# Optimization experiments

Measured on AMD Instinct MI355X. Metric: run time of the kernel, lower is better.

Reference implementation:

```python
"""Two layers of a causal hybrid decoder trunk with parallel head groups (Hymba-style).

Each layer:
  x -> x + W_out · concat[ A(h), B(h), C(h) ],  h = RMSNorm(x)
  x -> x + SwiGLU(RMSNorm(x))
where ONE combined input projection W_in produces every column consumed by the three mixers:
  A: chunked causal spatial-gating MLP (gMLP SGU, 128-position chunks, per-group 128x128 lower-triangular W_s)
  B: gated DeltaNet (short causal conv on q/k/v, L2-normed q/k, per-head decay, delta rule, chunked WY form)
  C: LongNet-style dilated sliding-window attention, branches (128,1),(512,4),(2048,16), keys gathered by stride,
     QK-norm, ALiBi, branch outputs combined by their softmax denominators.
Input  x: (BATCH, SEQ, D_MODEL) float32.  Output: (BATCH, SEQ, D_MODEL).
"""
import jax, jax.numpy as jnp
from jax import lax
import numpy as np

D_MODEL = 2048
BATCH = 8
SEQ = 2048
DEPTH = 2

HEAD_DIM = 128
A_GROUPS = 4
A_WIDTH = A_GROUPS * HEAD_DIM
A_CHUNK = 128
B_HEADS = 6
B_WIDTH = B_HEADS * HEAD_DIM
B_CONV = 4
B_CHUNK = 64
C_HEADS = 6
C_WIDTH = C_HEADS * HEAD_DIM
C_BRANCHES = ((128, 1), (512, 4), (2048, 16))
C_BLOCK = 128
MIX_WIDTH = A_WIDTH + B_WIDTH + C_WIDTH
FFN_HIDDEN = -(-8 * D_MODEL // (3 * 256)) * 256
IN_SIZES = (A_WIDTH, A_WIDTH,
            B_WIDTH, B_WIDTH, B_WIDTH, B_WIDTH, B_HEADS, B_HEADS,
            C_WIDTH, C_WIDTH, C_WIDTH)
IN_TOTAL = sum(IN_SIZES)
EPS = 1e-6


def rms_norm(x, g):
    xf = x.astype(jnp.float32)
    y = xf * lax.rsqrt(jnp.mean(xf * xf, axis=-1, keepdims=True) + EPS)
    return (y * g.astype(jnp.float32)).astype(x.dtype)


def l2_norm(x):
    return x * lax.rsqrt(jnp.sum(x * x, axis=-1, keepdims=True) + EPS)


def chunked_spatial_gating(u, v, sgu_g, w_s, b_s):
    bsz, s, _ = u.shape
    nc = s // A_CHUNK
    u = jax.nn.gelu(u)
    v = rms_norm(jax.nn.gelu(v).reshape(bsz, s, A_GROUPS, HEAD_DIM), sgu_g)
    v = v.reshape(bsz, nc, A_CHUNK, A_GROUPS, HEAD_DIM)
    causal = jnp.tril(jnp.ones((A_CHUNK, A_CHUNK), dtype=bool))
    w = jnp.where(causal[None], w_s, jnp.zeros_like(w_s)).astype(v.dtype)
    z = jnp.einsum('gij,bcjgd->bcigd', w, v) + b_s.T.astype(v.dtype)[None, None, :, :, None]
    return u * z.reshape(bsz, s, A_WIDTH)


def causal_depthwise_conv(x, w):
    k = w.shape[0]
    s = x.shape[1]
    xp = jnp.pad(x, ((0, 0), (k - 1, 0), (0, 0)))
    return sum(xp[:, j:j + s] * w[j].astype(x.dtype) for j in range(k))


def gated_delta_net(q, k, v, gate, beta_logit, a, conv_w, a_log, dt_bias, o_norm_g):
    bsz, s, _ = q.shape
    f32 = jnp.float32
    qkv = jax.nn.silu(causal_depthwise_conv(jnp.concatenate([q, k, v], axis=-1), conv_w))
    q, k, v = jnp.split(qkv, 3, axis=-1)
    to_heads = lambda t: t.reshape(bsz, s, B_HEADS, HEAD_DIM).transpose(0, 2, 1, 3).astype(f32)
    q = l2_norm(to_heads(q)) * (HEAD_DIM ** -0.5)
    k = l2_norm(to_heads(k))
    v = to_heads(v)
    beta = jax.nn.sigmoid(beta_logit.astype(f32)).transpose(0, 2, 1)
    g = (-jnp.exp(a_log.astype(f32))[None, None, :]
         * jax.nn.softplus(a.astype(f32) + dt_bias.astype(f32)[None, None, :])).transpose(0, 2, 1)
    nc = s // B_CHUNK
    chunk = lambda t: t.reshape(t.shape[:2] + (nc, B_CHUNK) + t.shape[3:])
    q, k, v, beta, g = map(chunk, (q, k, v, beta, g))
    g = jnp.cumsum(g, axis=-1)
    causal = jnp.tril(jnp.ones((B_CHUNK, B_CHUNK), dtype=bool))
    strict = jnp.tril(jnp.ones((B_CHUNK, B_CHUNK), dtype=bool), -1)
    gdiff = g[..., :, None] - g[..., None, :]
    decay_mat = jnp.exp(jnp.where(causal, gdiff, -jnp.inf))
    k_beta = k * beta[..., None]
    a_mat = jnp.einsum('bhnid,bhnjd->bhnij', k_beta, k) * jnp.where(strict, decay_mat, 0.0)
    m = a_mat + jnp.eye(B_CHUNK, dtype=f32)
    rhs = jnp.concatenate([v * beta[..., None], k_beta * jnp.exp(g)[..., None]], axis=-1)
    sol = lax.linalg.triangular_solve(m, rhs, left_side=True, lower=True, unit_diagonal=True)
    u_vals, w_keys = jnp.split(sol, 2, axis=-1)
    attn_intra = jnp.einsum('bhnid,bhnjd->bhnij', q, k) * decay_mat

    def step(state, xs):
        q_c, k_c, u_c, w_c, g_c, attn_c = xs
        v_new = u_c - jnp.einsum('bhik,bhkv->bhiv', w_c, state)
        o_c = (jnp.einsum('bhik,bhkv->bhiv', q_c * jnp.exp(g_c)[..., None], state)
               + jnp.einsum('bhij,bhjv->bhiv', attn_c, v_new))
        g_last = g_c[..., -1:]
        state = (state * jnp.exp(g_last)[..., None]
                 + jnp.einsum('bhik,bhiv->bhkv', k_c * jnp.exp(g_last - g_c)[..., None], v_new))
        return state, o_c

    xs = tuple(jnp.moveaxis(t, 2, 0) for t in (q, k, u_vals, w_keys, g, attn_intra))
    state0 = jnp.zeros((bsz, B_HEADS, HEAD_DIM, HEAD_DIM), f32)
    _, o = lax.scan(step, state0, xs)
    o = jnp.moveaxis(o, 0, 2).reshape(bsz, B_HEADS, s, HEAD_DIM).transpose(0, 2, 1, 3)
    gate = gate.reshape(bsz, s, B_HEADS, HEAD_DIM)
    y = rms_norm(o, o_norm_g) * jax.nn.silu(gate.astype(f32))
    return y.astype(gate.dtype).reshape(bsz, s, B_WIDTH)


def dilated_branch(q, k, v, slopes, window, dilation):
    bsz, s, h, hd = q.shape
    span = window // dilation
    seg = s // dilation
    nb = -(-seg // C_BLOCK)
    lp = nb * C_BLOCK

    def to_blocks(t):
        t = t.reshape(bsz, seg, dilation, h, hd)
        t = jnp.pad(t, ((0, 0), (0, lp - seg), (0, 0), (0, 0), (0, 0)))
        return t.reshape(bsz, nb, C_BLOCK, dilation, h, hd)

    qb, kb, vb = map(to_blocks, (q, k, v))
    prev = lambda t: jnp.pad(t, ((0, 0), (1, 0), (0, 0), (0, 0), (0, 0), (0, 0)))[:, :-1]
    kb = jnp.concatenate([prev(kb), kb], axis=2)
    vb = jnp.concatenate([prev(vb), vb], axis=2)
    scores = jnp.einsum('bnqrhd,bnkrhd->bnrhqk', qb, kb).astype(jnp.float32) * (hd ** -0.5)
    qi = jnp.arange(C_BLOCK)[:, None]
    kj = jnp.arange(2 * C_BLOCK)[None, :]
    delta = C_BLOCK + qi - kj
    in_band = (delta >= 0) & (delta <= span)
    key_exists = (jnp.arange(nb)[:, None, None] > 0) | (kj >= C_BLOCK)[None]
    mask = in_band[None] & key_exists
    bias = -slopes[:, None, None] * (delta * dilation).astype(jnp.float32)[None]
    sc = jnp.where(mask[None, :, None, None], scores + bias[None, None, None], -jnp.inf)
    mx = jnp.max(sc, axis=-1, keepdims=True)
    p = jnp.exp(sc - mx)
    den = jnp.sum(p, axis=-1, keepdims=True)
    out = jnp.einsum('bnrhqk,bnkrhd->bnqrhd', (p / den).astype(v.dtype), vb)
    lse = (mx + jnp.log(den))[..., 0]
    out = out.reshape(bsz, lp, dilation, h, hd)[:, :seg].reshape(bsz, s, h, hd)
    lse = lse.transpose(0, 1, 4, 2, 3).reshape(bsz, lp, dilation, h)[:, :seg].reshape(bsz, s, h)
    return out, lse


def dilated_attention(q, k, v, q_g, k_g, slopes):
    bsz, s, _ = q.shape
    to_heads = lambda t: t.reshape(bsz, s, C_HEADS, HEAD_DIM)
    q = rms_norm(to_heads(q), q_g)
    k = rms_norm(to_heads(k), k_g)
    v = to_heads(v)
    outs, lses = zip(*(dilated_branch(q, k, v, slopes, w, r) for (w, r) in C_BRANCHES))
    wts = jax.nn.softmax(jnp.stack(lses, axis=0), axis=0)
    out = jnp.sum(wts[..., None] * jnp.stack(outs, axis=0).astype(jnp.float32), axis=0)
    return out.astype(v.dtype).reshape(bsz, s, C_WIDTH)


def setup_inputs(seed: int = 0) -> dict:
    key = jax.random.key(seed)
    ks = jax.random.split(key, 16)
    f32 = jnp.float32
    nrm = lambda k, shape, scale: jax.random.normal(k, shape, f32) * scale
    gain = lambda k, shape: 1.0 + 0.02 * jax.random.normal(k, shape, f32)
    dt = jnp.exp(jax.random.uniform(ks[7], (DEPTH, B_HEADS), f32, np.log(1e-3), np.log(1e-1)))
    return {
        "x": jax.random.normal(ks[0], (BATCH, SEQ, D_MODEL), f32),
        "norm1_g": gain(ks[1], (DEPTH, D_MODEL)),
        "w_in": nrm(ks[2], (DEPTH, D_MODEL, IN_TOTAL), D_MODEL ** -0.5),
        "sgu_norm_g": gain(ks[3], (DEPTH, A_GROUPS, HEAD_DIM)),
        "w_spatial": nrm(ks[4], (DEPTH, A_GROUPS, A_CHUNK, A_CHUNK), A_CHUNK ** -0.5),
        "b_spatial": gain(ks[5], (DEPTH, A_GROUPS, A_CHUNK)),
        "conv_w": nrm(ks[6], (DEPTH, B_CONV, 3 * B_WIDTH), B_CONV ** -0.5),
        "a_log": jnp.log(jax.random.uniform(ks[8], (DEPTH, B_HEADS), f32, 1.0, 16.0)),
        "dt_bias": dt + jnp.log(-jnp.expm1(-dt)),
        "o_norm_g": gain(ks[9], (DEPTH, HEAD_DIM)),
        "q_norm_g": gain(ks[10], (DEPTH, HEAD_DIM)),
        "k_norm_g": gain(ks[11], (DEPTH, HEAD_DIM)),
        "w_out": nrm(ks[12], (DEPTH, MIX_WIDTH, D_MODEL), MIX_WIDTH ** -0.5),
        "norm2_g": gain(ks[13], (DEPTH, D_MODEL)),
        "w_gate_up": nrm(ks[14], (DEPTH, D_MODEL, 2 * FFN_HIDDEN), D_MODEL ** -0.5),
        "w_down": nrm(ks[15], (DEPTH, FFN_HIDDEN, D_MODEL), FFN_HIDDEN ** -0.5),
    }


def reference(x, norm1_g, w_in, sgu_norm_g, w_spatial, b_spatial, conv_w, a_log, dt_bias,
              o_norm_g, q_norm_g, k_norm_g, w_out, norm2_g, w_gate_up, w_down):
    slopes = jnp.exp2(-8.0 * (jnp.arange(C_HEADS, dtype=jnp.float32) + 1.0) / C_HEADS)
    offsets = np.cumsum(IN_SIZES)[:-1].tolist()
    for layer in range(DEPTH):
        h = rms_norm(x, norm1_g[layer])
        proj = jnp.einsum('bsd,de->bse', h, w_in[layer])
        (a_u, a_v, b_q, b_k, b_v, b_gate, b_beta, b_a, c_q, c_k, c_v) = jnp.split(proj, offsets, axis=-1)
        y_a = chunked_spatial_gating(a_u, a_v, sgu_norm_g[layer], w_spatial[layer], b_spatial[layer])
        y_b = gated_delta_net(b_q, b_k, b_v, b_gate, b_beta, b_a, conv_w[layer], a_log[layer],
                              dt_bias[layer], o_norm_g[layer])
        y_c = dilated_attention(c_q, c_k, c_v, q_norm_g[layer], k_norm_g[layer], slopes)
        mix = jnp.concatenate([y_a, y_b, y_c], axis=-1)
        x = x + jnp.einsum('bse,ed->bsd', mix, w_out[layer])
        h = rms_norm(x, norm2_g[layer])
        gt, up = jnp.split(jnp.einsum('bsd,df->bsf', h, w_gate_up[layer]), 2, axis=-1)
        x = x + jnp.einsum('bsf,fd->bsd', jax.nn.silu(gt) * up, w_down[layer])
    return x
```

## Files before the change

kernel.hip:

```cpp
#include <hip/hip_runtime.h>
#include <hip/hip_cooperative_groups.h>
#include <cstdio>
#include <cstdint>
namespace cg = cooperative_groups;
namespace pg8 {
#define PG8_LAS __attribute__((address_space(3)))
typedef unsigned short bf16_t;
typedef short bf16x8 __attribute__((ext_vector_type(8)));
typedef float f32x4 __attribute__((ext_vector_type(4)));
typedef unsigned u32x4 __attribute__((ext_vector_type(4)));
constexpr int BM = 256, BK = 64, HALF = 128, HTB = HALF * BK * 2  , STAGE_BYTES = 8 * HTB, NXCD = 8, WGM = 8;

__host__ __device__ __forceinline__ int lds_byte(int r, int c) { const int st = (r >> 4) * 2 + (c >> 5), rr = r & 15, cc = c & 31, ob = rr * 64 + cc * 2; return st * 1024 + (ob ^ (((ob >> 9) & 1) << 5)); }
__host__ __device__ __forceinline__ void stage_rc(int b, int& R, int& C) { const int st = b / 1024, sb = b % 1024, swz = sb ^ (((sb >> 9) & 1) << 5); R = (st >> 1) * 16 + swz / 64; C = (st & 1) * 32 + (swz % 64) / 2; }
__host__ __device__ __forceinline__ int perm32(int rho) { const int n = rho >> 4, i = rho & 15; return 8 * (i >> 2) + 4 * n + (i & 3); }

struct Unit { int pm, pn; };
struct Gemm { const bf16_t* A; const bf16_t* Bt; int M, N, K; };

struct StaticOrder {
    int nM, nN, nwg, G, c;
    __host__ __device__ void init(int M, int N, int G_, int c_) { nM = M / BM; nN = N / BM; nwg = nM * nN; G = G_; c = c_; }
    __host__ __device__ bool next(int i, Unit& u) const {
        const long L = (long)i * G + c; if (L >= nwg) return false;
// ... 207 lines not shown
constexpr int NPROJ = 6400, IN_TOTAL = 6412, FF = 5632;
constexpr int C_AU = 0, C_AV = 512, C_BQ = 1024, C_BK = 1792, C_BV = 2560, C_BG = 3328, C_CQ = 4096, C_CK = 4864, C_CV = 5632;
constexpr float EPS = 1e-6f, LOG2E = 1.4426950408889634f, LN2 = 0.6931471805599453f;
enum { I_X = 0, I_N1G, I_WIN, I_SGUG, I_WS, I_BS, I_CONVW, I_ALOG, I_DTB, I_ONG, I_QNG, I_KNG, I_WOUT, I_N2G, I_WGU, I_WDN };

constexpr size_t SZ_WIN = (size_t)NPROJ * DM * 2, SZ_WOUT = (size_t)DM * DM * 2, SZ_WGU = (size_t)2 * FF * DM * 2, SZ_WDN = (size_t)DM * FF * 2;
constexpr size_t SZ_WL = SZ_WIN + SZ_WOUT + SZ_WGU + SZ_WDN;
constexpr size_t WS_W = 0;
constexpr size_t WS_H = WS_W + DEPTH * SZ_WL;
constexpr size_t WS_PROJ = WS_H + (size_t)M * DM * 2;
constexpr size_t WS_BD = WS_PROJ + (size_t)M * NPROJ * 2;
constexpr size_t WS_DN = WS_BD + (size_t)M * 12 * 4;
constexpr int NCHUNK = NB * NH * 32;
constexpr size_t DN_WK = 0, DN_QG = 16384, DN_KDT = 32768, DN_UT = 49152, DN_ATT = 65536, DN_STRIDE = 73728;
constexpr size_t WS_GL = WS_DN + (size_t)NCHUNK * DN_STRIDE;
constexpr size_t WS_ODN = WS_GL + 8192;
constexpr size_t WS_OBR = WS_ODN + (size_t)M * 768 * 4;
constexpr size_t WS_LSE = WS_OBR + (size_t)3 * M * 768 * 2;
constexpr size_t WS_CTL = WS_LSE + (size_t)3 * M * 6 * 4;
constexpr size_t CTL_BYTES = 16384;
constexpr size_t WS_END = WS_CTL + CTL_BYTES;
constexpr int LDS_BYTES = 143360;
constexpr int NTHR = 512;
constexpr int NSCAN = 96;

DI unsigned pk2(float lo, float hi) { f32x2 v = {lo, hi}; bf16x2_t b = __builtin_convertvector(v, bf16x2_t); return __builtin_bit_cast(unsigned, b); }
DI float bflo(unsigned w) { return __uint_as_float(w << 16); }
DI float bfhi(unsigned w) { return __uint_as_float(w & 0xffff0000u); }
DI f32x4 mfma16(bf16x8 a, bf16x8 b, f32x4 c) { return __builtin_amdgcn_mfma_f32_16x16x32_bf16(a, b, c, 0, 0, 0); }
DI s16x4 tr4(const LAS unsigned char* p) { return __builtin_bit_cast(s16x4, __builtin_amdgcn_ds_read_tr16_b64_v4i16((LAS v4i16_t*)p)); }
DI bf16x8 tr_frag(const LAS unsigned char* p0, const LAS unsigned char* p1) { const s16x4 lo = tr4(p0), hi = tr4(p1); return __builtin_shufflevector(lo, hi, 0, 1, 2, 3, 4, 5, 6, 7); }
DI bf16x8 ld_frag(const LAS unsigned char* p) { return *(const LAS bf16x8*)p; }
DI void lds_barrier() { asm volatile("s_waitcnt lgkmcnt(0)" ::: "memory"); __builtin_amdgcn_s_barrier(); asm volatile("" ::: "memory"); }
DI int opaque(int x) { asm volatile("" : "+v"(x)); return x; }
DI float wave_sum(float v) {
#pragma unroll
    for (int o = 1; o < 64; o <<= 1) v += __shfl_xor(v, o);
    return v;
}
DI float sigmoid_f(float x) { return __builtin_amdgcn_rcpf(1.0f + __expf(-x)); }
DI float silu_f(float x) { return x * sigmoid_f(x); }
DI float gelu_tanh(float x) { const float u = 0.7978845608028654f * (x + 0.044715f * x * x * x); return x * sigmoid_f(2.0f * u); }
DI void unpack8(const u32x4 w, float* f) { f[0] = bflo(w.x); f[1] = bfhi(w.x); f[2] = bflo(w.y); f[3] = bfhi(w.y); f[4] = bflo(w.z); f[5] = bfhi(w.z); f[6] = bflo(w.w); f[7] = bfhi(w.w); }
DI u32x4 pack8(const float* f) { u32x4 w; w.x = pk2(f[0], f[1]); w.y = pk2(f[2], f[3]); w.z = pk2(f[4], f[5]); w.w = pk2(f[6], f[7]); return w; }
DI u32x2 pack4(const f32x4 v) { u32x2 w; w.x = pk2(v[0], v[1]); w.y = pk2(v[2], v[3]); return w; }

DI void transpose_item(const float* W, int K, int Nsrc, int src_col0, bf16* WT, int dst_row0, int k0, LAS float* scr, int lane) {
// ... 151 lines not shown
        for (int e = 0; e < 4; ++e) { const u32x4 raw = *(const u32x4*)(src + 8 * e); unpack8(raw, y + 8 * e); }
#pragma unroll
        for (int e = 0; e < 32; ++e) { y[e] = gelu_tanh(y[e]); ss += y[e] * y[e]; }
        ss += __shfl_xor(ss, 1); ss += __shfl_xor(ss, 2);
        const float rs = 1.0f / sqrtf(ss * (1.0f / 128.0f) + EPS);
        const float* gg = sgu_g + g * 128 + p * 32;
#pragma unroll
        for (int e = 0; e < 4; ++e) { float t[8];
#pragma unroll
            for (int k = 0; k < 8; ++k) t[k] = y[8 * e + k] * rs * gg[8 * e + k];
            *(LAS u32x4*)(Vimg + i * 272 + p * 64 + e * 16) = pack8(t); }
        const float* wsrc = w_s + ((size_t)g * 128 + i) * 128 + p * 32;
#pragma unroll
        for (int e = 0; e < 4; ++e) { const f32x4 a = *(const f32x4*)(wsrc + 8 * e), bb = *(const f32x4*)(wsrc + 8 * e + 4); float t[8];
#pragma unroll
            for (int k = 0; k < 4; ++k) { t[k] = (p * 32 + 8 * e + k <= i) ? a[k] : 0.f; t[4 + k] = (p * 32 + 8 * e + 4 + k <= i) ? bb[k] : 0.f; }
            *(LAS u32x4*)(Wimg + i * 272 + p * 64 + e * 16) = pack8(t); }
    }
    __syncthreads();
    const int w = tid >> 6, lane = tid & 63, r = lane & 15, q = lane >> 4;
    f32x4 acc[8];
#pragma unroll
    for (int dt = 0; dt < 8; ++dt) acc[dt] = (f32x4){0.f, 0.f, 0.f, 0.f};
    const int nks = (16 * (w + 1) + 31) >> 5;
    for (int ks = 0; ks < nks; ++ks) {
        const bf16x8 bfr = ld_frag(Wimg + (16 * w + r) * 272 + (32 * ks + 8 * q) * 2);
#pragma unroll
        for (int dt = 0; dt < 8; ++dt) { const LAS unsigned char* p0 = Vimg + (32 * ks + 8 * q + (r >> 2)) * 272 + (16 * dt + 4 * (r & 3)) * 2;
            acc[dt] = mfma16(tr_frag(p0, p0 + 4 * 272), bfr, acc[dt]); }
    }
    const int i = 16 * w + r; const float bsv = b_s[g * 128 + i];
    const bf16* up = proj + (row0 + i) * NPROJ + C_AU + g * 128 + 4 * q;
    bf16* op = mix + (row0 + i) * DM + g * 128 + 4 * q;
#pragma unroll
    for (int dt = 0; dt < 8; ++dt) { const u32x2 uu = *(const u32x2*)(up + 16 * dt);
        f32x4 o; o[0] = gelu_tanh(bflo(uu.x)) * (acc[dt][0] + bsv); o[1] = gelu_tanh(bfhi(uu.x)) * (acc[dt][1] + bsv); o[2] = gelu_tanh(bflo(uu.y)) * (acc[dt][2] + bsv); o[3] = gelu_tanh(bfhi(uu.y)) * (acc[dt][3] + bsv);
        *(u32x2*)(op + 16 * dt) = pack4(o); }
    __syncthreads();
}

DI void attn_item(int item, const bf16* proj, const float* qg, const float* kg, bf16* obr, float* lse, LAS unsigned char* lds, int tid0) {
    const int tid = opaque(tid0);
    const int sub = item % 48, bh = item / 48, h = bh % NH, b = bh / NH;
    int br, rr, n;
    if (sub < 16) { br = 0; rr = 0; n = sub; } else if (sub < 32) { br = 1; rr = (sub - 16) >> 2; n = (sub - 16) & 3; } else { br = 2; rr = sub - 32; n = 0; }
    const int dil = 1 << (2 * br);
    LAS unsigned char* Kimg = lds; LAS unsigned char* Vimg = lds + 256 * 272;
    const bf16* base = proj + (size_t)b * SEQ * NPROJ + h * 128;
    {
        const int piece = tid & 15;
        float kgv[8];
#pragma unroll
        for (int e = 0; e < 8; ++e) kgv[e] = kg[piece * 8 + e];
#pragma unroll 2
        for (int i = 0; i < 8; ++i) {
            const int row = (tid >> 4) + 32 * i, L = (n - 1) * 128 + row;
            u32x4 kv = {0u, 0u, 0u, 0u}, vv = {0u, 0u, 0u, 0u};
            if (L >= 0) { const bf16* p = base + (size_t)(L * dil + rr) * NPROJ + piece * 8; kv = *(const u32x4*)(p + C_CK); vv = *(const u32x4*)(p + C_CV); }
            float kf[8]; unpack8(kv, kf); float ss = 0.f;
#pragma unroll
            for (int e = 0; e < 8; ++e) ss += kf[e] * kf[e];
            ss += __shfl_xor(ss, 1); ss += __shfl_xor(ss, 2); ss += __shfl_xor(ss, 4); ss += __shfl_xor(ss, 8);
            const float rs = 1.0f / sqrtf(ss * (1.0f / 128.0f) + EPS);
#pragma unroll
            for (int e = 0; e < 8; ++e) kf[e] = kf[e] * rs * kgv[e];
            *(LAS u32x4*)(Kimg + row * 272 + piece * 16) = pack8(kf);
            *(LAS u32x4*)(Vimg + row * 272 + piece * 16) = vv;
        }
    }
    const int w = tid >> 6, lane = tid & 63, r = lane & 15, q = lane >> 4;
    const int qi = 16 * w + r, tokq = (n * 128 + qi) * dil + rr;
    bf16x8 qf[4];
    {
        const bf16* qp = base + (size_t)tokq * NPROJ + C_CQ + 8 * q;
        float qv[32]; float ss = 0.f;
#pragma unroll
        for (int s = 0; s < 4; ++s) { const u32x4 raw = *(const u32x4*)(qp + 32 * s); unpack8(raw, qv + 8 * s); }
#pragma unroll
        for (int e = 0; e < 32; ++e) ss += qv[e] * qv[e];
        ss += __shfl_xor(ss, 16); ss += __shfl_xor(ss, 32);
        const float rs = (1.0f / sqrtf(ss * (1.0f / 128.0f) + EPS)) * (0.08838834764831845f * LOG2E);
// ... 46 lines not shown
    if (q == 0) lse[orow * 6 + h] = (mx + __builtin_amdgcn_logf(l)) * LN2;
    __syncthreads();
}
DI void attn_combine(const bf16* obr, const float* lse, bf16* mix, int gi0, int nthreads) {
    const int gi = opaque(gi0);
    constexpr int UN = 4;
    for (int idx0 = gi; idx0 < M * 96; idx0 += nthreads * UN) {
        float l[UN][3]; u32x4 raw[UN][3]; int row[UN], c8[UN];
#pragma unroll
        for (int u = 0; u < UN; ++u) { int idx = idx0 + u * nthreads; if (idx >= M * 96) idx = M * 96 - 1; row[u] = idx / 96; c8[u] = idx % 96; const int h = c8[u] >> 4;
#pragma unroll
            for (int br = 0; br < 3; ++br) { l[u][br] = lse[((size_t)br * M + row[u]) * 6 + h]; raw[u][br] = *(const u32x4*)(obr + ((size_t)br * M + row[u]) * 768 + c8[u] * 8); } }
#pragma unroll
        for (int u = 0; u < UN; ++u) {
            const float mx = fmaxf(l[u][0], fmaxf(l[u][1], l[u][2]));
            float w0 = __expf(l[u][0] - mx), w1 = __expf(l[u][1] - mx), w2 = __expf(l[u][2] - mx); const float inv = 1.0f / (w0 + w1 + w2); w0 *= inv; w1 *= inv; w2 *= inv;
            float a[8], bq[8], cc[8]; unpack8(raw[u][0], a); unpack8(raw[u][1], bq); unpack8(raw[u][2], cc);
#pragma unroll
            for (int e = 0; e < 8; ++e) a[e] = w0 * a[e] + w1 * bq[e] + w2 * cc[e];
            if (idx0 + u * nthreads < M * 96) *(u32x4*)(mix + (size_t)row[u] * DM + 1280 + c8[u] * 8) = pack8(a);
        }
    }
}
DI void dn_conv16(const bf16* proj, int b, int tpos, int col, const float* cw, float* y) {
    float acc[16];
#pragma unroll
    for (int e = 0; e < 16; ++e) acc[e] = 0.f;
#pragma unroll
    for (int j = 0; j < 4; ++j) { const int tt = tpos - 3 + j;
        u32x4 x0 = {0u, 0u, 0u, 0u}, x1 = {0u, 0u, 0u, 0u};
        if (tt >= 0) { const bf16* p = proj + ((size_t)b * SEQ + tt) * NPROJ + col; x0 = *(const u32x4*)p; x1 = *(const u32x4*)(p + 8); }
        float xf[16]; unpack8(x0, xf); unpack8(x1, xf + 8);
        const f32x4* wp = (const f32x4*)(cw + (size_t)j * 2304);
#pragma unroll
        for (int e4 = 0; e4 < 4; ++e4) { const f32x4 wv = wp[e4];
#pragma unroll
            for (int k = 0; k < 4; ++k) acc[4 * e4 + k] += wv[k] * xf[4 * e4 + k]; } }
#pragma unroll
    for (int e = 0; e < 16; ++e) y[e] = silu_f(acc[e]);
}
DI void dn_prep_item(int item, const bf16* proj, const float* bd, const float* conv_w, const float* a_log, const float* dt_bias, unsigned char* dnall, float* gl_out, LAS unsigned char* lds, int tid0) {
    const int tid = opaque(tid0);
    const int n = item & 31, bh = item >> 5, h = bh % NH, b = bh / NH, t0 = 64 * n;
    unsigned char* dn = dnall + (size_t)item * DN_STRIDE;
    LAS unsigned char* Kimg = lds; LAS unsigned char* Qimg = lds + 17408; LAS unsigned char* KBG = lds + 34816; LAS unsigned char* VB = lds + 52224;
    LAS unsigned char* Amat = lds + 69632; LAS unsigned char* Timg = lds + 87040; LAS float* G = (LAS float*)(lds + 96256); LAS float* BETA = (LAS float*)(lds + 96512);
    const int w = tid >> 6, lane = tid & 63, r = lane & 15, q = lane >> 4;
    if (w == 0) {
        const size_t row = (size_t)b * SEQ + t0 + lane;
        const float bl = bd[row * 12 + h], av = bd[row * 12 + 6 + h];
        const float xx = av + dt_bias[h];
        const float sp = xx > 20.f ? xx : log1pf(expf(xx));
        float gs = -expf(a_log[h]) * sp;
#pragma unroll
        for (int o = 1; o < 64; o <<= 1) { const float t = __shfl_up(gs, o); if (lane >= o) gs += t; }
        G[lane] = gs; BETA[lane] = 1.0f / (1.0f + expf(-bl));
    }
    __syncthreads();
    {
        const int i = tid >> 3, p = tid & 7;
        const float gi = G[i], bi = BETA[i], eg = expf(gi);
        float y[16];
        dn_conv16(proj, b, t0 + i, C_BQ + h * 128 + 16 * p, conv_w + h * 128 + 16 * p, y);
        { float ss = 0.f;
#pragma unroll
            for (int e = 0; e < 16; ++e) ss += y[e] * y[e];
            ss += __shfl_xor(ss, 1); ss += __shfl_xor(ss, 2); ss += __shfl_xor(ss, 4);
            const float rs = (1.0f / sqrtf(ss + EPS)) * 0.08838834764831845f;
            float t[16], tg[16];
#pragma unroll
            for (int e = 0; e < 16; ++e) { t[e] = y[e] * rs; tg[e] = t[e] * eg; }
            *(LAS u32x4*)(Qimg + i * 272 + p * 32) = pack8(t); *(LAS u32x4*)(Qimg + i * 272 + p * 32 + 16) = pack8(t + 8);
            *(u32x4*)(dn + DN_QG + (i * 128 + 16 * p) * 2) = pack8(tg); *(u32x4*)(dn + DN_QG + (i * 128 + 16 * p + 8) * 2) = pack8(tg + 8); }
        dn_conv16(proj, b, t0 + i, C_BK + h * 128 + 16 * p, conv_w + 768 + h * 128 + 16 * p, y);
        { float ss = 0.f;
#pragma unroll
            for (int e = 0; e < 16; ++e) ss += y[e] * y[e];
            ss += __shfl_xor(ss, 1); ss += __shfl_xor(ss, 2); ss += __shfl_xor(ss, 4);
            const float rs = 1.0f / sqrtf(ss + EPS);
            float t[16], tg[16];
#pragma unroll
            for (int e = 0; e < 16; ++e) { t[e] = y[e] * rs; tg[e] = t[e] * (bi * eg); }
            *(LAS u32x4*)(Kimg + i * 272 + p * 32) = pack8(t); *(LAS u32x4*)(Kimg + i * 272 + p * 32 + 16) = pack8(t + 8);
            *(LAS u32x4*)(KBG + i * 272 + p * 32) = pack8(tg); *(LAS u32x4*)(KBG + i * 272 + p * 32 + 16) = pack8(tg + 8); }
        dn_conv16(proj, b, t0 + i, C_BV + h * 128 + 16 * p, conv_w + 1536 + h * 128 + 16 * p, y);
        { float t[16];
#pragma unroll
            for (int e = 0; e < 16; ++e) t[e] = y[e] * bi;
            *(LAS u32x4*)(VB + i * 272 + p * 32) = pack8(t); *(LAS u32x4*)(VB + i * 272 + p * 32 + 16) = pack8(t + 8); }
    }
    __syncthreads();
    {
        const int it = w & 3;
        const int i = 16 * it + r; const float gi = G[i], bi = BETA[i];
#pragma unroll
        for (int e = 0; e < 2; ++e) { const int jt = 2 * (w >> 2) + e;
            f32x4 kk = {0.f, 0.f, 0.f, 0.f}, qk = {0.f, 0.f, 0.f, 0.f};
#pragma unroll
            for (int s = 0; s < 4; ++s) { const bf16x8 a = ld_frag(Kimg + (16 * jt + r) * 272 + (32 * s + 8 * q) * 2);
                kk = mfma16(a, ld_frag(Kimg + (16 * it + r) * 272 + (32 * s + 8 * q) * 2), kk);
                qk = mfma16(a, ld_frag(Qimg + (16 * it + r) * 272 + (32 * s + 8 * q) * 2), qk); }
            f32x4 av, at;
#pragma unroll
            for (int jj = 0; jj < 4; ++jj) { const int j = 16 * jt + 4 * q + jj; const float dec = (j <= i) ? expf(gi - G[j]) : 0.f;
                av[jj] = (j < i) ? bi * kk[jj] * dec : 0.f; at[jj] = qk[jj] * dec; }
            *(LAS f32x4*)(Amat + i * 272 + (16 * jt + 4 * q) * 4) = av;
            *(u32x2*)(dn + DN_ATT + (i * 64 + 16 * jt + 4 * q) * 2) = pack4(at); }
    }
// ... 53 lines not shown
#pragma unroll
        for (int ks = 0; ks < 2; ++ks) tf[ks] = ld_frag(Timg + (16 * ct + r) * 144 + (32 * ks + 8 * q) * 2);
        float dk4[4];
#pragma unroll
        for (int jj = 0; jj < 4; ++jj) dk4[jj] = expf(glast - G[16 * ct + 4 * q + jj]);
#pragma unroll
        for (int e = 0; e < 4; ++e) { const int dt = 4 * (w >> 2) + e;
            f32x4 au = {0.f, 0.f, 0.f, 0.f}, aw = {0.f, 0.f, 0.f, 0.f};
#pragma unroll
            for (int ks = 0; ks < 2; ++ks) { const int ro = (32 * ks + 8 * q + (r >> 2)) * 272 + (16 * dt + 4 * (r & 3)) * 2;
                au = mfma16(tf[ks], tr_frag(VB + ro, VB + ro + 4 * 272), au);
                aw = mfma16(tr_frag(KBG + ro, KBG + ro + 4 * 272), tf[ks], aw); }
            *(u32x2*)(dn + DN_UT + ((16 * dt + r) * 64 + 16 * ct + 4 * q) * 2) = pack4(au);
            *(u32x2*)(dn + DN_WK + ((16 * ct + r) * 128 + 16 * dt + 4 * q) * 2) = pack4(aw);
            const s16x4 kv = tr4(Kimg + (16 * ct + 4 * q + (r >> 2)) * 272 + (16 * dt + 4 * (r & 3)) * 2);
            f32x4 kd;
#pragma unroll
            for (int jj = 0; jj < 4; ++jj) kd[jj] = __uint_as_float(((unsigned)(unsigned short)kv[jj]) << 16) * dk4[jj];
            *(u32x2*)(dn + DN_KDT + ((16 * dt + r) * 64 + 16 * ct + 4 * q) * 2) = pack4(kd); }
        if (tid == 0) gl_out[item] = expf(glast);
    }
    __syncthreads();
}
struct ScanOps { bf16x8 wf[4], qf[4], af[2]; u32x2 uu[2]; float g; };
DI void scan_load(ScanOps& o, const unsigned char* dn, const float* gl, int ci, int ct, int dvs, int dvt0, int nt0, int r, int q) {
#pragma unroll
    for (int ks = 0; ks < 4; ++ks) { o.wf[ks] = *(const bf16x8*)(dn + DN_WK + ((16 * ct + r) * 128 + 32 * ks + 8 * q) * 2); o.qf[ks] = *(const bf16x8*)(dn + DN_QG + ((16 * ct + r) * 128 + 32 * ks + 8 * q) * 2); }
#pragma unroll
    for (int e = 0; e < 2; ++e) o.uu[e] = *(const u32x2*)(dn + DN_UT + ((dvs * 64 + 16 * (dvt0 + e) + r) * 64 + 16 * ct + 4 * q) * 2);
#pragma unroll
    for (int ks = 0; ks < 2; ++ks) o.af[ks] = *(const bf16x8*)(dn + DN_ATT + ((16 * ct + r) * 64 + 32 * ks + 8 * q) * 2);
    o.g = gl[ci];
}
DI void scan_step(const ScanOps& c, const unsigned char* dn, f32x4 (&Sacc)[4], float* op, LAS unsigned char* Simg, LAS unsigned char* VNT, int ct, int dvt0, int mt, int nt0, int r, int q) {
    f32x4 wsa[2], qsa[2];
    bf16x8 kf[4][2];
#pragma unroll
    for (int e = 0; e < 4; ++e)
#pragma unroll
        for (int ks = 0; ks < 2; ++ks) kf[e][ks] = *(const bf16x8*)(dn + DN_KDT + ((16 * (nt0 + e) + r) * 64 + 32 * ks + 8 * q) * 2);
#pragma unroll
    for (int e = 0; e < 2; ++e) { wsa[e] = (f32x4){0.f, 0.f, 0.f, 0.f}; qsa[e] = (f32x4){0.f, 0.f, 0.f, 0.f}; }
#pragma unroll
    for (int ks = 0; ks < 4; ++ks)
#pragma unroll
        for (int e = 0; e < 2; ++e) { const LAS unsigned char* p0 = Simg + (32 * ks + 8 * q + (r >> 2)) * 144 + (16 * (dvt0 + e) + 4 * (r & 3)) * 2;
            const bf16x8 sf = tr_frag(p0, p0 + 4 * 144);
            wsa[e] = mfma16(c.wf[ks], sf, wsa[e]); qsa[e] = mfma16(c.qf[ks], sf, qsa[e]); }
#pragma unroll
    for (int e = 0; e < 2; ++e) { const int dv = 16 * (dvt0 + e) + r; const u32x2 uu = c.uu[e];
        f32x4 vn; vn[0] = bflo(uu.x) - wsa[e][0]; vn[1] = bfhi(uu.x) - wsa[e][1]; vn[2] = bflo(uu.y) - wsa[e][2]; vn[3] = bfhi(uu.y) - wsa[e][3];
        *(LAS u32x2*)(VNT + dv * 144 + (16 * ct + 4 * q) * 2) = pack4(vn); }
    lds_barrier();
#pragma unroll
    for (int ks = 0; ks < 2; ++ks)
#pragma unroll
        for (int e = 0; e < 2; ++e) qsa[e] = mfma16(c.af[ks], ld_frag(VNT + (16 * (dvt0 + e) + r) * 144 + (32 * ks + 8 * q) * 2), qsa[e]);
#pragma unroll
    for (int e = 0; e < 2; ++e)
#pragma unroll
        for (int jj = 0; jj < 4; ++jj) op[(size_t)jj * 768 + 16 * (dvt0 + e)] = qsa[e][jj];
    bf16x8 af2[2];
#pragma unroll
    for (int ks = 0; ks < 2; ++ks) af2[ks] = ld_frag(VNT + (16 * mt + r) * 144 + (32 * ks + 8 * q) * 2);
#pragma unroll
    for (int e = 0; e < 4; ++e) { Sacc[e] = Sacc[e] * c.g;
#pragma unroll
        for (int ks = 0; ks < 2; ++ks) Sacc[e] = mfma16(af2[ks], kf[e][ks], Sacc[e]);
        *(LAS u32x2*)(Simg + (16 * (nt0 + e) + r) * 144 + (16 * mt + 4 * q) * 2) = pack4(Sacc[e]); }
    lds_barrier();
}
DI void dn_scan_item(int item, const unsigned char* dnall, const float* gl, float* odn, LAS unsigned char* lds, int tid0) {
    const int tid = opaque(tid0);
    const int dvs = item & 1, bh = item >> 1, h = bh % NH, b = bh / NH;
    LAS unsigned char* Simg = lds; LAS unsigned char* VNT = lds + 18432;
    for (int u = tid; u < 18432 / 16; u += NTHR) *(LAS u32x4*)(Simg + u * 16) = (u32x4){0u, 0u, 0u, 0u};
    const int w = tid >> 6, lane = tid & 63, r = lane & 15, q = lane >> 4;
    const int ct = w >> 1, dvt0 = 2 * (w & 1), mt = w & 3, nt0 = 4 * (w >> 2);
    f32x4 Sacc[4];
#pragma unroll
    for (int e = 0; e < 4; ++e) Sacc[e] = (f32x4){0.f, 0.f, 0.f, 0.f};
    const unsigned char* dn0 = dnall + (size_t)(bh * 32) * DN_STRIDE;
    float* op0 = odn + ((size_t)b * SEQ + 16 * ct + 4 * q) * 768 + h * 128 + dvs * 64 + r;
    ScanOps A, B;
    scan_load(A, dn0, gl, bh * 32, ct, dvs, dvt0, nt0, r, q);
    __syncthreads();
#pragma unroll 1
    for (int n = 0; n < 32; n += 2) {
        scan_load(B, dn0 + (size_t)(n + 1) * DN_STRIDE, gl, bh * 32 + n + 1, ct, dvs, dvt0, nt0, r, q);
        scan_step(A, dn0 + (size_t)n * DN_STRIDE, Sacc, op0 + (size_t)(64 * n) * 768, Simg, VNT, ct, dvt0, mt, nt0, r, q);
        const int n2 = (n + 2 < 32) ? n + 2 : 31;
        scan_load(A, dn0 + (size_t)n2 * DN_STRIDE, gl, bh * 32 + n2, ct, dvs, dvt0, nt0, r, q);
        scan_step(B, dn0 + (size_t)(n + 1) * DN_STRIDE, Sacc, op0 + (size_t)(64 * (n + 1)) * 768, Simg, VNT, ct, dvt0, mt, nt0, r, q);
    }
}
DI void dn_gate_phase(const float* odn, const bf16* proj, const float* ong, bf16* mix, int gw, int ngw, int lane0) {
    const int lane = opaque(lane0);
    const int sub = lane >> 4, l16 = lane & 15;
    float gv[8];
#pragma unroll
    for (int e = 0; e < 8; ++e) gv[e] = ong[l16 * 8 + e];
    constexpr int UN = 4, NIT = M * NH / 4;
    for (int it0 = gw; it0 < NIT; it0 += ngw * UN) {
        f32x4 o0[UN], o1[UN]; u32x4 graw[UN]; int row[UN], hh[UN];
#pragma unroll
        for (int u = 0; u < UN; ++u) { int it = it0 + u * ngw; if (it >= NIT) it = NIT - 1; const int idx = it * 4 + sub; row[u] = idx / NH; hh[u] = idx % NH;
            const float* op = odn + (size_t)row[u] * 768 + hh[u] * 128 + l16 * 8; o0[u] = *(const f32x4*)op; o1[u] = *(const f32x4*)(op + 4);
            graw[u] = *(const u32x4*)(proj + (size_t)row[u] * NPROJ + C_BG + hh[u] * 128 + l16 * 8); }
#pragma unroll
        for (int u = 0; u < UN; ++u) {
            float ss = (o0[u][0] * o0[u][0] + o0[u][1] * o0[u][1]) + (o0[u][2] * o0[u][2] + o0[u][3] * o0[u][3]) + (o1[u][0] * o1[u][0] + o1[u][1] * o1[u][1]) + (o1[u][2] * o1[u][2] + o1[u][3] * o1[u][3]);
            ss += __shfl_xor(ss, 1); ss += __shfl_xor(ss, 2); ss += __shfl_xor(ss, 4); ss += __shfl_xor(ss, 8);
            const float rs = 1.0f / sqrtf(ss * (1.0f / 128.0f) + EPS);
            float gt[8]; unpack8(graw[u], gt);
            float y[8];
#pragma unroll
            for (int e = 0; e < 4; ++e) { y[e] = o0[u][e] * rs * gv[e] * silu_f(gt[e]); y[4 + e] = o1[u][e] * rs * gv[4 + e] * silu_f(gt[4 + e]); }
// ... 43 lines not shown
    bool rep_done = false;
#pragma unroll 1
    for (int s = 1; s < DEPTH * 9; ++s) {
        const int l = s / 9, ph = s - 9 * l;
        const unsigned char* wl = ws + WS_W + (size_t)l * SZ_WL;
        if (ph == 0) {
            norm_phase(a.out, a.in[I_N1G] + (size_t)l * DM, Hb, a.in[I_WIN] + (size_t)l * DM * IN_TOTAL, BD, lds, gw, ngw, tid, lane);
        } else if (ph == 1) {
            pg8::Gemm g{Hb, (const bf16*)wl, M, NPROJ, DM}; pg8::StaticOrder S; S.init(M, NPROJ, G, bx);
            pg8::EpiBf16<0> E{PROJ, NPROJ, nullptr, 0, 0, 1.f};
            pg8::gemm_phase<pg8::EpiBf16<0>, pg8::StaticOrder, true, true>(lds, g, S, E);
        } else if (ph == 2) {
#ifndef M1_REP_TYPE
#define M1_REP_TYPE -1
#endif
            for (int it = bx; it < 2304 + 1536 + 512; it += G)
            for (int rr = 0; rr < (((it < 2304) ? 0 : (it < 3840) ? 1 : 2) == M1_REP_TYPE ? 2 : 1); ++rr) {
                if (it < 2304) attn_item(it, PROJ, a.in[I_QNG] + l * HD, a.in[I_KNG] + l * HD, OBR, LSE, lds, tid);
                else if (it < 2304 + 1536) dn_prep_item(it - 2304, PROJ, BD, a.in[I_CONVW] + (size_t)l * 4 * 2304, a.in[I_ALOG] + l * NH, a.in[I_DTB] + l * NH, DN, GL, lds, tid);
                else sgu_item(it - 3840, PROJ, a.in[I_SGUG] + l * 512, a.in[I_WS] + (size_t)l * 4 * 128 * 128, a.in[I_BS] + l * 512, MIX, lds, tid);
            }
        } else if (ph == 3) {
            if (G > NSCAN) {
                if (bx < NSCAN) dn_scan_item(bx, DN, GL, ODN, lds, tid);
                else attn_combine(OBR, LSE, MIX, (bx - NSCAN) * NTHR + tid, (G - NSCAN) * NTHR);
            } else {
                for (int it = bx; it < NSCAN; it += G) { dn_scan_item(it, DN, GL, ODN, lds, tid); __syncthreads(); }
                attn_combine(OBR, LSE, MIX, bx * NTHR + tid, G * NTHR);
            }
        } else if (ph == 4) {
            dn_gate_phase(ODN, PROJ, a.in[I_ONG] + l * HD, MIX, gw, ngw, lane);
        } else if (ph == 5) {
            pg8::Gemm g{MIX, (const bf16*)(wl + SZ_WIN), M, DM, DM}; pg8::StaticOrder S; S.init(M, DM, G, bx);
            pg8::EpiResF32 E{(l == 0) ? a.in[I_X] : a.out, a.out, DM};
            pg8::gemm_phase<pg8::EpiResF32, pg8::StaticOrder, true, true>(lds, g, S, E);
        } else if (ph == 6) {
            norm_phase(a.out, a.in[I_N2G] + (size_t)l * DM, Hb, nullptr, nullptr, lds, gw, ngw, tid, lane);
        } else if (ph == 7) {
            pg8::Gemm g{Hb, (const bf16*)(wl + SZ_WIN + SZ_WOUT), M, 2 * FF, DM}; pg8::StaticOrder S; S.init(M, 2 * FF, G, bx);
            pg8::EpiSwiGLU E{ACT, FF};
            pg8::gemm_phase<pg8::EpiSwiGLU, pg8::StaticOrder, true, true>(lds, g, S, E);
        } else {
            pg8::Gemm g{ACT, (const bf16*)(wl + SZ_WIN + SZ_WOUT + SZ_WGU), M, DM, FF}; pg8::StaticOrder S; S.init(M, DM, G, bx);
            pg8::EpiResF32 E{a.out, a.out, DM};
            pg8::gemm_phase<pg8::EpiResF32, pg8::StaticOrder, true, true>(lds, g, S, E);
        }
        if (s + 1 < DEPTH * 9) xcd_barrier(xbar);
// ... 25 lines not shown
```

Measured before the change: 4.205 ms.

## Split DeltaNet scan across 4 value slices, XCD-aware mapping, prefetch loads

The DeltaNet chunk scan now splits each batch-head's value dimension into four 32-wide slices instead of two, doubling the number of scan blocks to 192 and halving per-block state and MFMA work. Scan items are mapped so the four slices of one head land on the same XCD, letting them share the L2. Several loads are hoisted ahead of compute: the u operand in the SGU item, K/V gathers in attention (full unroll), and the q/k/v conv inputs in DN prep, with conv weights staged in LDS. In exchange, fewer blocks are left for the concurrent attention combine, the shared K/chunk loads are redundantly re-read by more blocks, and register pressure rises.

```diff
diff --git a/kernel.hip b/kernel.hip
--- a/kernel.hip
+++ b/kernel.hip
@@ -253,7 +253,7 @@
 constexpr size_t WS_END = WS_CTL + CTL_BYTES;
 constexpr int LDS_BYTES = 143360;
 constexpr int NTHR = 512;
-constexpr int NSCAN = 96;
+constexpr int NSCAN = 192;
 
 DI unsigned pk2(float lo, float hi) { f32x2 v = {lo, hi}; bf16x2_t b = __builtin_convertvector(v, bf16x2_t); return __builtin_bit_cast(unsigned, b); }
 DI float bflo(unsigned w) { return __uint_as_float(w << 16); }
@@ -451,6 +451,11 @@
     f32x4 acc[8];
 #pragma unroll
     for (int dt = 0; dt < 8; ++dt) acc[dt] = (f32x4){0.f, 0.f, 0.f, 0.f};
+    const int i = 16 * w + r; const float bsv = b_s[g * 128 + i];
+    const bf16* up = proj + (row0 + i) * NPROJ + C_AU + g * 128 + 4 * q;
+    u32x2 uua[8];
+#pragma unroll
+    for (int dt = 0; dt < 8; ++dt) uua[dt] = *(const u32x2*)(up + 16 * dt);
     const int nks = (16 * (w + 1) + 31) >> 5;
     for (int ks = 0; ks < nks; ++ks) {
         const bf16x8 bfr = ld_frag(Wimg + (16 * w + r) * 272 + (32 * ks + 8 * q) * 2);
@@ -458,11 +463,9 @@
         for (int dt = 0; dt < 8; ++dt) { const LAS unsigned char* p0 = Vimg + (32 * ks + 8 * q + (r >> 2)) * 272 + (16 * dt + 4 * (r & 3)) * 2;
             acc[dt] = mfma16(tr_frag(p0, p0 + 4 * 272), bfr, acc[dt]); }
     }
-    const int i = 16 * w + r; const float bsv = b_s[g * 128 + i];
-    const bf16* up = proj + (row0 + i) * NPROJ + C_AU + g * 128 + 4 * q;
     bf16* op = mix + (row0 + i) * DM + g * 128 + 4 * q;
 #pragma unroll
-    for (int dt = 0; dt < 8; ++dt) { const u32x2 uu = *(const u32x2*)(up + 16 * dt);
+    for (int dt = 0; dt < 8; ++dt) { const u32x2 uu = uua[dt];
         f32x4 o; o[0] = gelu_tanh(bflo(uu.x)) * (acc[dt][0] + bsv); o[1] = gelu_tanh(bfhi(uu.x)) * (acc[dt][1] + bsv); o[2] = gelu_tanh(bflo(uu.y)) * (acc[dt][2] + bsv); o[3] = gelu_tanh(bfhi(uu.y)) * (acc[dt][3] + bsv);
         *(u32x2*)(op + 16 * dt) = pack4(o); }
     __syncthreads();
@@ -481,11 +484,17 @@
         float kgv[8];
 #pragma unroll
         for (int e = 0; e < 8; ++e) kgv[e] = kg[piece * 8 + e];
-#pragma unroll 2
+        u32x4 kva[8], vva[8];
+#pragma unroll
         for (int i = 0; i < 8; ++i) {
             const int row = (tid >> 4) + 32 * i, L = (n - 1) * 128 + row;
-            u32x4 kv = {0u, 0u, 0u, 0u}, vv = {0u, 0u, 0u, 0u};
-            if (L >= 0) { const bf16* p = base + (size_t)(L * dil + rr) * NPROJ + piece * 8; kv = *(const u32x4*)(p + C_CK); vv = *(const u32x4*)(p + C_CV); }
+            kva[i] = (u32x4){0u, 0u, 0u, 0u}; vva[i] = (u32x4){0u, 0u, 0u, 0u};
+            if (L >= 0) { const bf16* p = base + (size_t)(L * dil + rr) * NPROJ + piece * 8; kva[i] = *(const u32x4*)(p + C_CK); vva[i] = *(const u32x4*)(p + C_CV); }
+        }
+#pragma unroll
+        for (int i = 0; i < 8; ++i) {
+            const int row = (tid >> 4) + 32 * i;
+            const u32x4 kv = kva[i], vv = vva[i];
             float kf[8]; unpack8(kv, kf); float ss = 0.f;
 #pragma unroll
             for (int e = 0; e < 8; ++e) ss += kf[e] * kf[e];
@@ -578,16 +587,20 @@
         }
     }
 }
-DI void dn_conv16(const bf16* proj, int b, int tpos, int col, const float* cw, float* y) {
+DI void dn_conv_load(const bf16* proj, int b, int tpos, int col, u32x4* x) {
+#pragma unroll
+    for (int j = 0; j < 4; ++j) { const int tt = tpos - 3 + j;
+        x[2 * j] = (u32x4){0u, 0u, 0u, 0u}; x[2 * j + 1] = (u32x4){0u, 0u, 0u, 0u};
+        if (tt >= 0) { const bf16* p = proj + ((size_t)b * SEQ + tt) * NPROJ + col; x[2 * j] = *(const u32x4*)p; x[2 * j + 1] = *(const u32x4*)(p + 8); } }
+}
+DI void dn_conv16(const u32x4* x, const LAS float* cw  , float* y) {
     float acc[16];
 #pragma unroll
     for (int e = 0; e < 16; ++e) acc[e] = 0.f;
 #pragma unroll
-    for (int j = 0; j < 4; ++j) { const int tt = tpos - 3 + j;
-        u32x4 x0 = {0u, 0u, 0u, 0u}, x1 = {0u, 0u, 0u, 0u};
-        if (tt >= 0) { const bf16* p = proj + ((size_t)b * SEQ + tt) * NPROJ + col; x0 = *(const u32x4*)p; x1 = *(const u32x4*)(p + 8); }
-        float xf[16]; unpack8(x0, xf); unpack8(x1, xf + 8);
-        const f32x4* wp = (const f32x4*)(cw + (size_t)j * 2304);
+    for (int j = 0; j < 4; ++j) {
+        float xf[16]; unpack8(x[2 * j], xf); unpack8(x[2 * j + 1], xf + 8);
+        const LAS f32x4* wp = (const LAS f32x4*)(cw + j * 128);
 #pragma unroll
         for (int e4 = 0; e4 < 4; ++e4) { const f32x4 wv = wp[e4];
 #pragma unroll
@@ -602,6 +615,12 @@
     LAS unsigned char* Kimg = lds; LAS unsigned char* Qimg = lds + 17408; LAS unsigned char* KBG = lds + 34816; LAS unsigned char* VB = lds + 52224;
     LAS unsigned char* Amat = lds + 69632; LAS unsigned char* Timg = lds + 87040; LAS float* G = (LAS float*)(lds + 96256); LAS float* BETA = (LAS float*)(lds + 96512);
     const int w = tid >> 6, lane = tid & 63, r = lane & 15, q = lane >> 4;
+    LAS float* CW = (LAS float*)(lds + 101888);
+    if (tid < 384) { const int tq = tid >> 7, rem = tid & 127, j = rem >> 5, c4 = (rem & 31) * 4;
+        *(LAS f32x4*)(CW + (tq * 4 + j) * 128 + c4) = *(const f32x4*)(conv_w + (size_t)j * 2304 + tq * 768 + h * 128 + c4); }
+    u32x4 xq[8], xk[8], xv[8];
+    { const int i = tid >> 3, p = tid & 7;
+      dn_conv_load(proj, b, t0 + i, C_BQ + h * 128 + 16 * p, xq); dn_conv_load(proj, b, t0 + i, C_BK + h * 128 + 16 * p, xk); dn_conv_load(proj, b, t0 + i, C_BV + h * 128 + 16 * p, xv); }
     if (w == 0) {
         const size_t row = (size_t)b * SEQ + t0 + lane;
         const float bl = bd[row * 12 + h], av = bd[row * 12 + 6 + h];
@@ -617,7 +636,7 @@
         const int i = tid >> 3, p = tid & 7;
         const float gi = G[i], bi = BETA[i], eg = expf(gi);
         float y[16];
-        dn_conv16(proj, b, t0 + i, C_BQ + h * 128 + 16 * p, conv_w + h * 128 + 16 * p, y);
+        dn_conv16(xq, CW + 0 * 512 + 16 * p, y);
         { float ss = 0.f;
 #pragma unroll
             for (int e = 0; e < 16; ++e) ss += y[e] * y[e];
@@ -628,7 +647,7 @@
             for (int e = 0; e < 16; ++e) { t[e] = y[e] * rs; tg[e] = t[e] * eg; }
             *(LAS u32x4*)(Qimg + i * 272 + p * 32) = pack8(t); *(LAS u32x4*)(Qimg + i * 272 + p * 32 + 16) = pack8(t + 8);
             *(u32x4*)(dn + DN_QG + (i * 128 + 16 * p) * 2) = pack8(tg); *(u32x4*)(dn + DN_QG + (i * 128 + 16 * p + 8) * 2) = pack8(tg + 8); }
-        dn_conv16(proj, b, t0 + i, C_BK + h * 128 + 16 * p, conv_w + 768 + h * 128 + 16 * p, y);
+        dn_conv16(xk, CW + 1 * 512 + 16 * p, y);
         { float ss = 0.f;
 #pragma unroll
             for (int e = 0; e < 16; ++e) ss += y[e] * y[e];
@@ -639,7 +658,7 @@
             for (int e = 0; e < 16; ++e) { t[e] = y[e] * rs; tg[e] = t[e] * (bi * eg); }
             *(LAS u32x4*)(Kimg + i * 272 + p * 32) = pack8(t); *(LAS u32x4*)(Kimg + i * 272 + p * 32 + 16) = pack8(t + 8);
             *(LAS u32x4*)(KBG + i * 272 + p * 32) = pack8(tg); *(LAS u32x4*)(KBG + i * 272 + p * 32 + 16) = pack8(tg + 8); }
-        dn_conv16(proj, b, t0 + i, C_BV + h * 128 + 16 * p, conv_w + 1536 + h * 128 + 16 * p, y);
+        dn_conv16(xv, CW + 2 * 512 + 16 * p, y);
         { float t[16];
 #pragma unroll
             for (int e = 0; e < 16; ++e) t[e] = y[e] * bi;
@@ -739,77 +758,67 @@
     }
     __syncthreads();
 }
-struct ScanOps { bf16x8 wf[4], qf[4], af[2]; u32x2 uu[2]; float g; };
-DI void scan_load(ScanOps& o, const unsigned char* dn, const float* gl, int ci, int ct, int dvs, int dvt0, int nt0, int r, int q) {
+struct ScanOps { bf16x8 wf[4], qf[4], af[2], kf[2][2]; u32x2 uu; float g; };
+DI void scan_load(ScanOps& o, const unsigned char* dn, const float* gl, int ci, int ct, int dvq, int dvt, int nt0, int r, int q) {
 #pragma unroll
     for (int ks = 0; ks < 4; ++ks) { o.wf[ks] = *(const bf16x8*)(dn + DN_WK + ((16 * ct + r) * 128 + 32 * ks + 8 * q) * 2); o.qf[ks] = *(const bf16x8*)(dn + DN_QG + ((16 * ct + r) * 128 + 32 * ks + 8 * q) * 2); }
-#pragma unroll
-    for (int e = 0; e < 2; ++e) o.uu[e] = *(const u32x2*)(dn + DN_UT + ((dvs * 64 + 16 * (dvt0 + e) + r) * 64 + 16 * ct + 4 * q) * 2);
+    o.uu = *(const u32x2*)(dn + DN_UT + ((dvq * 32 + 16 * dvt + r) * 64 + 16 * ct + 4 * q) * 2);
 #pragma unroll
     for (int ks = 0; ks < 2; ++ks) o.af[ks] = *(const bf16x8*)(dn + DN_ATT + ((16 * ct + r) * 64 + 32 * ks + 8 * q) * 2);
+#pragma unroll
+    for (int e = 0; e < 2; ++e)
+#pragma unroll
+        for (int ks = 0; ks < 2; ++ks) o.kf[e][ks] = *(const bf16x8*)(dn + DN_KDT + ((16 * (nt0 + e) + r) * 64 + 32 * ks + 8 * q) * 2);
     o.g = gl[ci];
 }
-DI void scan_step(const ScanOps& c, const unsigned char* dn, f32x4 (&Sacc)[4], float* op, LAS unsigned char* Simg, LAS unsigned char* VNT, int ct, int dvt0, int mt, int nt0, int r, int q) {
-    f32x4 wsa[2], qsa[2];
-    bf16x8 kf[4][2];
-#pragma unroll
-    for (int e = 0; e < 4; ++e)
-#pragma unroll
-        for (int ks = 0; ks < 2; ++ks) kf[e][ks] = *(const bf16x8*)(dn + DN_KDT + ((16 * (nt0 + e) + r) * 64 + 32 * ks + 8 * q) * 2);
-#pragma unroll
-    for (int e = 0; e < 2; ++e) { wsa[e] = (f32x4){0.f, 0.f, 0.f, 0.f}; qsa[e] = (f32x4){0.f, 0.f, 0.f, 0.f}; }
-#pragma unroll
-    for (int ks = 0; ks < 4; ++ks)
-#pragma unroll
-        for (int e = 0; e < 2; ++e) { const LAS unsigned char* p0 = Simg + (32 * ks + 8 * q + (r >> 2)) * 144 + (16 * (dvt0 + e) + 4 * (r & 3)) * 2;
-            const bf16x8 sf = tr_frag(p0, p0 + 4 * 144);
-            wsa[e] = mfma16(c.wf[ks], sf, wsa[e]); qsa[e] = mfma16(c.qf[ks], sf, qsa[e]); }
-#pragma unroll
-    for (int e = 0; e < 2; ++e) { const int dv = 16 * (dvt0 + e) + r; const u32x2 uu = c.uu[e];
-        f32x4 vn; vn[0] = bflo(uu.x) - wsa[e][0]; vn[1] = bfhi(uu.x) - wsa[e][1]; vn[2] = bflo(uu.y) - wsa[e][2]; vn[3] = bfhi(uu.y) - wsa[e][3];
-        *(LAS u32x2*)(VNT + dv * 144 + (16 * ct + 4 * q) * 2) = pack4(vn); }
+DI void scan_step(const ScanOps& c, f32x4 (&Sacc)[2], float* op, LAS unsigned char* Simg, LAS unsigned char* VNT, int ct, int dvt, int mt, int nt0, int r, int q) {
+    f32x4 wsa = {0.f, 0.f, 0.f, 0.f}, qsa = {0.f, 0.f, 0.f, 0.f};
+#pragma unroll
+    for (int ks = 0; ks < 4; ++ks) { const LAS unsigned char* p0 = Simg + (32 * ks + 8 * q + (r >> 2)) * 80 + (16 * dvt + 4 * (r & 3)) * 2;
+        const bf16x8 sf = tr_frag(p0, p0 + 4 * 80);
+        wsa = mfma16(c.wf[ks], sf, wsa); qsa = mfma16(c.qf[ks], sf, qsa); }
+    { const int dv = 16 * dvt + r; const u32x2 uu = c.uu;
+      f32x4 vn; vn[0] = bflo(uu.x) - wsa[0]; vn[1] = bfhi(uu.x) - wsa[1]; vn[2] = bflo(uu.y) - wsa[2]; vn[3] = bfhi(uu.y) - wsa[3];
+      *(LAS u32x2*)(VNT + dv * 144 + (16 * ct + 4 * q) * 2) = pack4(vn); }
     lds_barrier();
 #pragma unroll
-    for (int ks = 0; ks < 2; ++ks)
-#pragma unroll
-        for (int e = 0; e < 2; ++e) qsa[e] = mfma16(c.af[ks], ld_frag(VNT + (16 * (dvt0 + e) + r) * 144 + (32 * ks + 8 * q) * 2), qsa[e]);
-#pragma unroll
-    for (int e = 0; e < 2; ++e)
-#pragma unroll
-        for (int jj = 0; jj < 4; ++jj) op[(size_t)jj * 768 + 16 * (dvt0 + e)] = qsa[e][jj];
+    for (int ks = 0; ks < 2; ++ks) qsa = mfma16(c.af[ks], ld_frag(VNT + (16 * dvt + r) * 144 + (32 * ks + 8 * q) * 2), qsa);
+#pragma unroll
+    for (int jj = 0; jj < 4; ++jj) op[(size_t)jj * 768] = qsa[jj];
     bf16x8 af2[2];
 #pragma unroll
     for (int ks = 0; ks < 2; ++ks) af2[ks] = ld_frag(VNT + (16 * mt + r) * 144 + (32 * ks + 8 * q) * 2);
 #pragma unroll
-    for (int e = 0; e < 4; ++e) { Sacc[e] = Sacc[e] * c.g;
-#pragma unroll
-        for (int ks = 0; ks < 2; ++ks) Sacc[e] = mfma16(af2[ks], kf[e][ks], Sacc[e]);
-        *(LAS u32x2*)(Simg + (16 * (nt0 + e) + r) * 144 + (16 * mt + 4 * q) * 2) = pack4(Sacc[e]); }
+    for (int e = 0; e < 2; ++e) { Sacc[e] = Sacc[e] * c.g;
+#pragma unroll
+        for (int ks = 0; ks < 2; ++ks) Sacc[e] = mfma16(af2[ks], c.kf[e][ks], Sacc[e]);
+        *(LAS u32x2*)(Simg + (16 * (nt0 + e) + r) * 80 + (16 * mt + 4 * q) * 2) = pack4(Sacc[e]); }
     lds_barrier();
 }
 DI void dn_scan_item(int item, const unsigned char* dnall, const float* gl, float* odn, LAS unsigned char* lds, int tid0) {
     const int tid = opaque(tid0);
-    const int dvs = item & 1, bh = item >> 1, h = bh % NH, b = bh / NH;
-    LAS unsigned char* Simg = lds; LAS unsigned char* VNT = lds + 18432;
-    for (int u = tid; u < 18432 / 16; u += NTHR) *(LAS u32x4*)(Simg + u * 16) = (u32x4){0u, 0u, 0u, 0u};
+    const int dvq = item & 3, bh = item >> 2, h = bh % NH, b = bh / NH;
+    LAS unsigned char* Simg = lds; LAS unsigned char* VNT = lds + 10240;
+    for (int u = tid; u < 10240 / 16; u += NTHR) *(LAS u32x4*)(Simg + u * 16) = (u32x4){0u, 0u, 0u, 0u};
     const int w = tid >> 6, lane = tid & 63, r = lane & 15, q = lane >> 4;
-    const int ct = w >> 1, dvt0 = 2 * (w & 1), mt = w & 3, nt0 = 4 * (w >> 2);
-    f32x4 Sacc[4];
-#pragma unroll
-    for (int e = 0; e < 4; ++e) Sacc[e] = (f32x4){0.f, 0.f, 0.f, 0.f};
+    const int ct = w >> 1, dvt = w & 1, mt = w & 1, nt0 = 2 * (w >> 1);
+    f32x4 Sacc[2];
+#pragma unroll
+    for (int e = 0; e < 2; ++e) Sacc[e] = (f32x4){0.f, 0.f, 0.f, 0.f};
     const unsigned char* dn0 = dnall + (size_t)(bh * 32) * DN_STRIDE;
-    float* op0 = odn + ((size_t)b * SEQ + 16 * ct + 4 * q) * 768 + h * 128 + dvs * 64 + r;
+    float* op0 = odn + ((size_t)b * SEQ + 16 * ct + 4 * q) * 768 + h * 128 + dvq * 32 + 16 * dvt + r;
     ScanOps A, B;
-    scan_load(A, dn0, gl, bh * 32, ct, dvs, dvt0, nt0, r, q);
+    scan_load(A, dn0, gl, bh * 32, ct, dvq, dvt, nt0, r, q);
     __syncthreads();
 #pragma unroll 1
     for (int n = 0; n < 32; n += 2) {
-        scan_load(B, dn0 + (size_t)(n + 1) * DN_STRIDE, gl, bh * 32 + n + 1, ct, dvs, dvt0, nt0, r, q);
-        scan_step(A, dn0 + (size_t)n * DN_STRIDE, Sacc, op0 + (size_t)(64 * n) * 768, Simg, VNT, ct, dvt0, mt, nt0, r, q);
+        scan_load(B, dn0 + (size_t)(n + 1) * DN_STRIDE, gl, bh * 32 + n + 1, ct, dvq, dvt, nt0, r, q);
+        scan_step(A, Sacc, op0 + (size_t)(64 * n) * 768, Simg, VNT, ct, dvt, mt, nt0, r, q);
         const int n2 = (n + 2 < 32) ? n + 2 : 31;
-        scan_load(A, dn0 + (size_t)n2 * DN_STRIDE, gl, bh * 32 + n2, ct, dvs, dvt0, nt0, r, q);
-        scan_step(B, dn0 + (size_t)(n + 1) * DN_STRIDE, Sacc, op0 + (size_t)(64 * (n + 1)) * 768, Simg, VNT, ct, dvt0, mt, nt0, r, q);
-    }
+        scan_load(A, dn0 + (size_t)n2 * DN_STRIDE, gl, bh * 32 + n2, ct, dvq, dvt, nt0, r, q);
+        scan_step(B, Sacc, op0 + (size_t)(64 * (n + 1)) * 768, Simg, VNT, ct, dvt, mt, nt0, r, q);
+    }
+    __syncthreads();
 }
 DI void dn_gate_phase(const float* odn, const bf16* proj, const float* ong, bf16* mix, int gw, int ngw, int lane0) {
     const int lane = opaque(lane0);
@@ -899,7 +908,8 @@
             }
         } else if (ph == 3) {
             if (G > NSCAN) {
-                if (bx < NSCAN) dn_scan_item(bx, DN, GL, ODN, lds, tid);
+                if (bx < NSCAN) { const int xcd = bx & 7, slot = bx >> 3;
+                    dn_scan_item(((xcd * 6 + (slot >> 2)) << 2) | (slot & 3), DN, GL, ODN, lds, tid); }
                 else attn_combine(OBR, LSE, MIX, (bx - NSCAN) * NTHR + tid, (G - NSCAN) * NTHR);
             } else {
                 for (int it = bx; it < NSCAN; it += G) { dn_scan_item(it, DN, GL, ODN, lds, tid); __syncthreads(); }
```

New measurement: 4.063 ms. 3.4% less time.
